# Performance work log

Hardware: AMD Instinct MI355X
Metric: run time of the kernel (lower is better)

Reference implementation:

```python
import math
import jax
import jax.numpy as jnp
from jax import lax

D_MODEL = 1024
BATCH = 8
SEQ = 2048
DEPTH = 4
DEC_BATCH = 128
DEC_SEQ = 4
PAST_LEN = 2048

HEAD_DIM = 64
A_GROUPS = 4
A_WIDTH = A_GROUPS * HEAD_DIM
A_CONV = 3
B_HEADS = 6
B_DK = HEAD_DIM
B_DV = HEAD_DIM
B_WIDTH = B_HEADS * B_DV
B_QKV = 2 * B_HEADS * B_DK + B_WIDTH
B_CONV = 4
GDN_CHUNK = 64
C_PAIRS = ((128, 1), (512, 4), (2048, 16))
C_HPG = 2
C_HEADS = len(C_PAIRS) * C_HPG
C_WIDTH = C_HEADS * HEAD_DIM
ATTN_BLOCK = 128
ROT_DIM = HEAD_DIM // 4
ROPE_THETA = 500000.0
MIX_WIDTH = A_WIDTH + B_WIDTH + C_WIDTH
EPS = 1e-6
NEG = -1e30
IN_SPLITS = (A_WIDTH, A_WIDTH, A_WIDTH, A_WIDTH,
             B_HEADS * B_DK, B_HEADS * B_DK, B_WIDTH, B_WIDTH, B_HEADS, B_HEADS,
             C_WIDTH, C_WIDTH, C_WIDTH, C_WIDTH)
IN_WIDTH = sum(IN_SPLITS)


def rmsnorm(x, w):
    xf = x.astype(jnp.float32)
    y = xf * lax.rsqrt(jnp.mean(xf * xf, axis=-1, keepdims=True) + EPS) * w.astype(jnp.float32)
    return y.astype(x.dtype)


def l2norm(x):
    return x * lax.rsqrt(jnp.sum(x * x, axis=-1, keepdims=True) + 1e-6)


def split_cols(u):
    out, start = [], 0
    for n in IN_SPLITS:
        out.append(u[..., start:start + n])
        start += n
    return out


def partial_rope(x, pos):
    half = ROT_DIM // 2
    inv_freq = ROPE_THETA ** (-jnp.arange(half, dtype=jnp.float32) * (2.0 / ROT_DIM))
    ang = pos.astype(jnp.float32)[:, None] * inv_freq[None, :]
    cos = jnp.cos(ang)[None, :, None, :]
    sin = jnp.sin(ang)[None, :, None, :]
    xf = x.astype(jnp.float32)
    x1, x2, rest = xf[..., :half], xf[..., half:ROT_DIM], xf[..., ROT_DIM:]
    return jnp.concatenate([x1 * cos - x2 * sin, x2 * cos + x1 * sin, rest], axis=-1).astype(x.dtype)


def causal_dwconv(x, buf, w):
    k_w = w.shape[0]
    t = x.shape[1]
    xp = jnp.concatenate([buf.astype(x.dtype), x], axis=1)
    y = xp[:, 0:t] * w[0]
    for j in range(1, k_w):
        y = y + xp[:, j:j + t] * w[j]
    return y, xp[:, -(k_w - 1):]


def gated_delta_rule(q, k, v, g, beta, s0):
    bsz, t, h, dk = k.shape
    dv = v.shape[-1]
    c = min(GDN_CHUNK, t)
    n = -(-t // c)
    pad = n * c - t

    def chunks(a):
        a = jnp.pad(a, [(0, 0), (0, pad)] + [(0, 0)] * (a.ndim - 2))
        a = a.reshape((bsz, n, c) + a.shape[2:])
        return jnp.moveaxis(a, 3, 1)

    qc, kc, vc, gc, bc = chunks(q), chunks(k), chunks(v), chunks(g), chunks(beta)
    gcum = jnp.cumsum(gc, axis=-1)
    tri = jnp.tril(jnp.ones((c, c), bool))
    strict = jnp.tril(jnp.ones((c, c), bool), -1)
    diff = gcum[..., :, None] - gcum[..., None, :]
    decay = jnp.where(tri, jnp.exp(jnp.where(tri, diff, 0.0)), 0.0)
    kb = kc * bc[..., None]
    lmat = jnp.where(strict, jnp.einsum('bhnid,bhnjd->bhnij', kb, kc) * decay, 0.0)
    eye = jnp.eye(c, dtype=jnp.float32)
    tinv = lax.linalg.triangular_solve(lmat + eye, jnp.broadcast_to(eye, lmat.shape),
                                       left_side=True, lower=True)
    u = tinv @ (vc * bc[..., None])
    w = tinv @ (kb * jnp.exp(gcum)[..., None])
    a_intra = jnp.einsum('bhnid,bhnjd->bhnij', qc, kc) * decay

    def step(s, xs):
        q_i, k_i, u_i, w_i, a_i, g_i = xs
        v_new = u_i - w_i @ s
        o = (q_i * jnp.exp(g_i)[..., None]) @ s + a_i @ v_new
        g_last = g_i[..., -1]
        s = s * jnp.exp(g_last)[..., None, None] + jnp.einsum(
            'bhcd,bhce->bhde', k_i * jnp.exp(g_last[..., None] - g_i)[..., None], v_new)
        return s, o

    xs = tuple(jnp.moveaxis(a, 2, 0) for a in (qc, kc, u, w, a_intra, gcum))
    s_fin, o = lax.scan(step, s0.astype(jnp.float32), xs)
    o = o.transpose(1, 0, 3, 2, 4).reshape(bsz, n * c, h, dv)[:, :t]
    return o, s_fin


def dilated_band_attention(q, k, v, dil, taps):
    bsz, t, h, d = q.shape
    ls = t // dil
    nb = -(-ls // ATTN_BLOCK)
    pad = nb * ATTN_BLOCK - ls

    def streams(a):
        a = a.reshape(bsz, ls, dil, h, d).transpose(0, 2, 1, 3, 4)
        a = jnp.pad(a, ((0, 0), (0, 0), (0, pad), (0, 0), (0, 0)))
        return a.reshape(bsz, dil, nb, ATTN_BLOCK, h, d).astype(jnp.float32)

    def with_prev(a):
        prev = jnp.pad(a[:, :, :-1], ((0, 0), (0, 0), (1, 0), (0, 0), (0, 0), (0, 0)))
        return jnp.concatenate([prev, a], axis=3)

    qs = streams(q)
    kk, vv = with_prev(streams(k)), with_prev(streams(v))
    s = jnp.einsum('brnqhd,brnkhd->brnqhk', qs, kk) * (HEAD_DIM ** -0.5)
    qi = jnp.arange(ATTN_BLOCK)[:, None]
    kj = jnp.arange(2 * ATTN_BLOCK)[None, :]
    dist = ATTN_BLOCK + qi - kj
    band = (dist >= 0) & (dist <= taps)
    blk = jnp.arange(nb)[:, None, None]
    valid = band[None] & ((blk > 0) | (kj >= ATTN_BLOCK)[None])
    s = jnp.where(valid[None, None, :, :, None, :], s, NEG)
    m = jnp.max(s, axis=-1, keepdims=True)
    p = jnp.exp(s - m)
    den = jnp.sum(p, axis=-1)
    o = jnp.einsum('brnqhk,brnkhd->brnqhd', p, vv) / den[..., None]
    lse = m[..., 0] + jnp.log(den)
    o = o.reshape(bsz, dil, nb * ATTN_BLOCK, h, d)[:, :, :ls].transpose(0, 2, 1, 3, 4).reshape(bsz, t, h, d)
    lse = lse.reshape(bsz, dil, nb * ATTN_BLOCK, h)[:, :, :ls].transpose(0, 2, 1, 3).reshape(bsz, t, h)
    return o, lse


def dilated_gather_attention(q, k, v, buf, dil, taps):
    bsz, td, h, d = q.shape
    lb = buf.shape[1]
    rel = jnp.arange(td)[:, None] - jnp.arange(taps + 1)[None, :] * dil
    in_new = rel >= 0
    idx_b = lb + rel
    valid = in_new | (idx_b >= 0)
    past = buf[:, jnp.clip(idx_b, 0, lb - 1)]
    ridx = jnp.clip(rel, 0, td - 1)
    sel = in_new[None, :, :, None, None]
    keys = jnp.where(sel, k[:, ridx], past[:, :, :, 0].astype(k.dtype)).astype(jnp.float32)
    vals = jnp.where(sel, v[:, ridx], past[:, :, :, 1].astype(v.dtype)).astype(jnp.float32)
    s = jnp.einsum('bqhd,bqkhd->bqhk', q.astype(jnp.float32), keys) * (HEAD_DIM ** -0.5)
    s = jnp.where(valid[None, :, None, :], s, NEG)
    m = jnp.max(s, axis=-1, keepdims=True)
    p = jnp.exp(s - m)
    den = jnp.sum(p, axis=-1)
    o = jnp.einsum('bqhk,bqkhd->bqhd', p, vals) / den[..., None]
    lse = m[..., 0] + jnp.log(den)
    return o, lse


def mixer_sublayer(hn, pos, buf_a, buf_b, s0, kv_bufs, w_in_l, w_out_l, conv_a_w_l, conv_b_w_l,
                   a_log_l, dt_bias_l, gdn_norm_w_l):
    bsz, t, _ = hn.shape
    u = hn @ w_in_l
    (a_x, a_cg, a_bg, a_z, b_q, b_k, b_v, b_z, b_a, b_b, c_q, c_k, c_v, c_z) = split_cols(u)

    a_conv, buf_a_new = causal_dwconv(a_cg * a_x, buf_a, conv_a_w_l)
    y_a = a_bg * a_conv * jax.nn.silu(a_z)

    qkv, buf_b_new = causal_dwconv(jnp.concatenate([b_q, b_k, b_v], axis=-1), buf_b, conv_b_w_l)
    qkv = jax.nn.silu(qkv).astype(jnp.float32)
    nqk = B_HEADS * B_DK
    gq = l2norm(qkv[..., :nqk].reshape(bsz, t, B_HEADS, B_DK)) * (B_DK ** -0.5)
    gk = l2norm(qkv[..., nqk:2 * nqk].reshape(bsz, t, B_HEADS, B_DK))
    gv = qkv[..., 2 * nqk:].reshape(bsz, t, B_HEADS, B_DV)
    g = -jnp.exp(a_log_l.astype(jnp.float32)) * jax.nn.softplus(
        b_a.astype(jnp.float32) + dt_bias_l.astype(jnp.float32))
    beta = jax.nn.sigmoid(b_b.astype(jnp.float32))
    o_b, s_new = gated_delta_rule(gq, gk, gv, g, beta, s0)
    y_b = rmsnorm(o_b, gdn_norm_w_l).reshape(bsz, t, B_WIDTH).astype(hn.dtype) * jax.nn.silu(b_z)

    cq = partial_rope(c_q.reshape(bsz, t, C_HEADS, HEAD_DIM), pos)
    ck = partial_rope(c_k.reshape(bsz, t, C_HEADS, HEAD_DIM), pos)
    cv = c_v.reshape(bsz, t, C_HEADS, HEAD_DIM)
    outs, lses, kv_new = [], [], []
    for gi, (win, dil) in enumerate(C_PAIRS):
        taps = win // dil
        qg = cq[:, :, gi * C_HPG:(gi + 1) * C_HPG]
        kg = ck[:, :, gi * C_HPG:(gi + 1) * C_HPG]
        vg = cv[:, :, gi * C_HPG:(gi + 1) * C_HPG]
        kv_rows = jnp.stack([kg, vg], axis=2)
        if kv_bufs is None:
            o, lse = dilated_band_attention(qg, kg, vg, dil, taps)
            kv_new.append(kv_rows[:, -min(win, t):])
        else:
            o, lse = dilated_gather_attention(qg, kg, vg, kv_bufs[gi], dil, taps)
            kv_new.append(kv_rows)
        outs.append(o)
        lses.append(lse)
    alpha = jax.nn.softmax(jnp.stack(lses, axis=2), axis=2)
    o_c = (jnp.stack(outs, axis=2) * alpha[..., None]).reshape(bsz, t, C_WIDTH).astype(hn.dtype)
    y_c = o_c * jax.nn.silu(c_z)

    mix = jnp.concatenate([y_a, y_b, y_c], axis=-1)
    return mix @ w_out_l, buf_a_new, buf_b_new, s_new, kv_new


def trunk(x, c, pos, conv_a_state, conv_b_state, gdn_state, kv_caches, w_in, w_out, w_ada, b_ada,
          norm_w, conv_a_w, conv_b_w, a_log, dt_bias, gdn_norm_w, final_norm_w, w_ada_final, b_ada_final):
    bsz = x.shape[0]
    new_a, new_b, new_g = [], [], []
    new_kv = [[] for _ in C_PAIRS]
    for l in range(DEPTH):
        if conv_a_state is None:
            buf_a = jnp.zeros((bsz, A_CONV - 1, A_WIDTH), x.dtype)
            buf_b = jnp.zeros((bsz, B_CONV - 1, B_QKV), x.dtype)
            s0 = jnp.zeros((bsz, B_HEADS, B_DK, B_DV), jnp.float32)
            kv_bufs = None
        else:
            buf_a = conv_a_state[l]
            buf_b = conv_b_state[l]
            s0 = gdn_state[l]
            kv_bufs = tuple(cc[l] for cc in kv_caches)
        shift, scale, gate = jnp.split(c @ w_ada[l] + b_ada[l], 3, axis=-1)
        hn = rmsnorm(x, norm_w[l]) * (1 + scale[:, None]) + shift[:, None]
        out, buf_a, buf_b, s_new, kv_rows = mixer_sublayer(
            hn, pos, buf_a, buf_b, s0, kv_bufs, w_in[l], w_out[l], conv_a_w[l], conv_b_w[l],
            a_log[l], dt_bias[l], gdn_norm_w[l])
        x = x + (1 + gate[:, None]) * out
        new_a.append(buf_a)
        new_b.append(buf_b)
        new_g.append(s_new)
        for gi in range(len(C_PAIRS)):
            new_kv[gi].append(kv_rows[gi])
    shift, scale = jnp.split(c @ w_ada_final + b_ada_final, 2, axis=-1)
    y = rmsnorm(x, final_norm_w) * (1 + scale[:, None]) + shift[:, None]
    return (y, jnp.stack(new_a), jnp.stack(new_b), jnp.stack(new_g),
            [jnp.stack(r) for r in new_kv])
# ... rest of the reference not shown
```

## Files before the change

kernel.hip:

```cpp
#include <hip/hip_runtime.h>
#include <cstdio>
#include <cstdint>
namespace pg8 {
#define PG8_LAS __attribute__((address_space(3)))
typedef unsigned short bf16_t;
typedef short bf16x8 __attribute__((ext_vector_type(8)));
typedef float f32x4 __attribute__((ext_vector_type(4)));
typedef unsigned u32x4 __attribute__((ext_vector_type(4)));
constexpr int BM = 256, BK = 64, HALF = 128, HTB = HALF * BK * 2  , STAGE_BYTES = 8 * HTB, NXCD = 8, WGM = 8;

__host__ __device__ __forceinline__ int lds_byte(int r, int c) { const int st = (r >> 4) * 2 + (c >> 5), rr = r & 15, cc = c & 31, ob = rr * 64 + cc * 2; return st * 1024 + (ob ^ (((ob >> 9) & 1) << 5)); }
__host__ __device__ __forceinline__ void stage_rc(int b, int& R, int& C) { const int st = b / 1024, sb = b % 1024, swz = sb ^ (((sb >> 9) & 1) << 5); R = (st >> 1) * 16 + swz / 64; C = (st & 1) * 32 + (swz % 64) / 2; }
__host__ __device__ __forceinline__ int perm32(int rho) { const int n = rho >> 4, i = rho & 15; return 8 * (i >> 2) + 4 * n + (i & 3); }

struct Unit { int pm, pn; };
struct Gemm { const bf16_t* A; const bf16_t* Bt; int M, N, K; };

struct StaticOrder {
    int nM, nN, nwg, G, c;
    __host__ __device__ void init(int M, int N, int G_, int c_) { nM = M / BM; nN = N / BM; nwg = nM * nN; G = G_; c = c_; }
    __host__ __device__ bool next(int i, Unit& u) const {
        const long L = (long)i * G + c; if (L >= nwg) return false;
        int wgid = (int)L; { const int q = nwg / NXCD, r = nwg % NXCD, xcd = wgid % NXCD, off = wgid / NXCD; wgid = (xcd < r ? xcd * (q + 1) : r * (q + 1) + (xcd - r) * q) + off; }
        const int nig = WGM * nN, gid = wgid / nig, fm = gid * WGM, gsz = (nM - fm) < WGM ? (nM - fm) : WGM;
// ... 405 lines not shown
        SYNC();
        if (w < 4) {
#pragma unroll 2
            for (int ss = 0; ss < 8; ++ss) { const int k0 = 256 * kq + 32 * ss + 8 * quad; float wv[8];
#pragma unroll
                for (int j = 0; j < 8; ++j) wv[j] = W[(size_t)(k0 + j) * ldw + l15];
                const bf16x8 bfr = __builtin_bit_cast(bf16x8, pack8(wv));
#pragma unroll
                for (int mt = 0; mt < 9; ++mt) acc[mt] = mfma16(lds_frag_a(cl, ADA_LDC, 16 * mt + l15, 32 * ss + 8 * quad), bfr, acc[mt]); } }
        SYNC();
    }
    if (w < 4) { const float bias = fin ? C.b_ada_final[n0 - 12288 + l15] : C.b_ada[n0 + l15]; float* MOD = WSP(float, WS_MOD);
#pragma unroll
        for (int mt = 0; mt < 9; ++mt)
#pragma unroll
            for (int r = 0; r < 4; ++r) { const int row = 16 * mt + 4 * quad + r; if (row < NBROW) MOD[(size_t)row * NMOD + n0 + l15] = acc[mt][r] + bias; } }
}
DEVFN void phase_p0a(const Ctx& C) {
    for (int g = C.cu; g < 224; g += C.ncu) adaln_group(C, g);
    LDSQ float* scr = (LDSQ float*)(C.lds + C.wave * 16384);
    const int gw = C.cu * 8 + C.wave, NGW = C.ncu * 8;
    bf16_t* WIN = WSP(bf16_t, WS_WIN); bf16_t* WOUT = WSP(bf16_t, WS_WOUT);
    constexpr int I_IN = 4 * 16 * 128, I_OUT = 4 * 16 * 32;
    for (int it = gw; it < I_IN + I_OUT; it += NGW) {
        int r = it;
        if (r < I_IN) { const int l = r / 2048, rr = r % 2048, kb = rr / 128, nb = rr % 128, nd = 32 * nb, ns = nd < 2560 ? nd : nd + 12;
            p0_transpose_item(C.w_in + (size_t)l * 1024 * IN_W, IN_W, ns, WIN + (size_t)l * 4096 * 1024, nd, 64 * kb, scr, C.lane); continue; }
        r -= I_IN;
        { const int l = r / 512, rr = r % 512, kb = rr / 32, nb = rr % 32;
            p0_transpose_item(C.w_out + (size_t)l * 1024 * 1024, 1024, 32 * nb, WOUT + (size_t)l * 1024 * 1024, 32 * nb, 64 * kb, scr, C.lane); }
    }
    const int gt = C.cu * 512 + C.tid, NGT = C.ncu * 512;
    bf16_t* WABT = WSP(bf16_t, WS_WAB);
    for (int i = gt; i < 4 * 16 * 1024; i += NGT) { const int l = i >> 14, j = (i >> 10) & 15, k = i & 1023; WABT[i] = (bf16_t)f2bf(j < 12 ? C.w_in[((size_t)l * 1024 + k) * IN_W + 2560 + j] : 0.f); }
    float* ROPE = WSP(float, WS_ROPE);
    for (int i = gt; i < 2052 * 8; i += NGT) { const int pos = i >> 3, j = i & 7;
        const float invf[8] = {1.0f, 0.1939227432012558f, 0.03760603070259094f, 0.007292664609849453f, 0.0014142135623842478f, 0.00027424818836152554f, 5.3182957344688475e-05f, 1.0313385246263351e-05f};
        float fr = 1.0f;
#pragma unroll
        for (int q = 0; q < 8; ++q) fr = (j == q) ? invf[q] : fr;
        const float ang = (float)pos * fr;
        const double a = (double)ang, tw = 6.283185307179586476925;
        const double kq = __builtin_floor(a / tw + 0.5); const float red = (float)(a - kq * tw);
        ROPE[pos * 16 + j] = FAST_COS(red); ROPE[pos * 16 + 8 + j] = FAST_SIN(red); }
}
DEVFN int brow_of(int m) { return m < M_P ? (m >> 11) : NBP + ((m - M_P) >> 2); }
DEVFN const float* xrow_l0(const Ctx& C, int m) { return m < M_P ? C.x_prompt + (size_t)m * 1024 : C.x_sample + (size_t)(m - M_P) * 1024; }
constexpr int NRM_LD = 1032;
DEVFN void phase_norm(const Ctx& C, int l) {
    const int gw = C.cu * 8 + C.wave, NGW = C.ncu * 8, lane = C.lane, quad = lane >> 4, l15 = lane & 15;
    const float* X = WSP(float, WS_X); bf16_t* HN = WSP(bf16_t, WS_HN); float* AB = WSP(float, WS_AB);
    const float* MOD = WSP(float, WS_MOD); const bf16_t* WABT = WSP(bf16_t, WS_WAB) + l * 16 * 1024;
    const f32x4* nw = (const f32x4*)(C.norm_w + l * 1024) + lane;
    LDSQ bf16_t* hl = (LDSQ bf16_t*)(C.lds + C.wave * (8 * NRM_LD * 2));
    for (int grp = gw; grp < M_T / 8; grp += NGW) {
        const int m0 = grp * 8;
        f32x4 gv[4], sv[4]; int cur = -1;
#pragma unroll 2
        for (int r = 0; r < 8; ++r) { const int m = m0 + r;
            const f32x4* xr = (const f32x4*)(l == 0 ? xrow_l0(C, m) : X + (size_t)m * 1024) + lane;
            f32x4 v[4]; float s = 0.f;
#pragma unroll
            for (int j = 0; j < 4; ++j) { v[j] = xr[64 * j]; s += (v[j].x * v[j].x + v[j].y * v[j].y) + (v[j].z * v[j].z + v[j].w * v[j].w); }
            const int br = brow_of(m);
            if (br != cur) { cur = br; const float* mod = MOD + (size_t)br * NMOD + l * 3072;
#pragma unroll
                for (int j = 0; j < 4; ++j) { sv[j] = ((const f32x4*)mod)[64 * j + lane]; gv[j] = nw[64 * j] * (((const f32x4*)(mod + 1024))[64 * j + lane] + 1.0f); } }
            const float rstd = RSQF(wave_sum(s) * (1.f / 1024.f) + 1e-6f);
            u32x2* o8 = (u32x2*)(HN + (size_t)m * 1024) + lane;
#pragma unroll
            for (int j = 0; j < 4; ++j) { const f32x4 y = v[j] * rstd * gv[j] + sv[j]; const u32x2 o = pack4(y); o8[64 * j] = o; *(LDSQ u32x2*)(hl + r * NRM_LD + 256 * j + 4 * lane) = o; } }
        WAVE_LDS_FENCE();
        f32x4 a0 = {0.f, 0.f, 0.f, 0.f}, a1 = a0, a2 = a0, a3 = a0;
#pragma unroll
        for (int s = 0; s < 32; s += 4) {
            a0 = mfma16(lds_frag_a(hl, NRM_LD, l15 & 7, 32 * s + 8 * quad), *(const bf16x8*)(WABT + l15 * 1024 + 32 * s + 8 * quad), a0);
            a1 = mfma16(lds_frag_a(hl, NRM_LD, l15 & 7, 32 * (s + 1) + 8 * quad), *(const bf16x8*)(WABT + l15 * 1024 + 32 * (s + 1) + 8 * quad), a1);
            a2 = mfma16(lds_frag_a(hl, NRM_LD, l15 & 7, 32 * (s + 2) + 8 * quad), *(const bf16x8*)(WABT + l15 * 1024 + 32 * (s + 2) + 8 * quad), a2);
            a3 = mfma16(lds_frag_a(hl, NRM_LD, l15 & 7, 32 * (s + 3) + 8 * quad), *(const bf16x8*)(WABT + l15 * 1024 + 32 * (s + 3) + 8 * quad), a3); }
        const f32x4 acc = (a0 + a1) + (a2 + a3);
        if (quad < 2 && l15 < 12) {
#pragma unroll
            for (int r = 0; r < 4; ++r) AB[(size_t)(m0 + 4 * quad + r) * 16 + l15] = acc[r]; }
        WAVE_LDS_FENCE();
    }
}
DEVFN void phase_final(const Ctx& C) {
    const int gw = C.cu * 8 + C.wave, NGW = C.ncu * 8;
    const float* X = WSP(float, WS_X); const float* MOD = WSP(float, WS_MOD);
    const f32x4* nw = (const f32x4*)C.final_norm_w + C.lane;
    for (int grp = gw; grp < M_T / 8; grp += NGW) {
        f32x4 gv[4], sv[4]; int cur = -1;
#pragma unroll 2
        for (int r = 0; r < 8; ++r) { const int m = grp * 8 + r;
            const f32x4* xr = (const f32x4*)(X + (size_t)m * 1024) + C.lane;
            f32x4 v[4]; float s = 0.f;
#pragma unroll
            for (int j = 0; j < 4; ++j) { v[j] = xr[64 * j]; s += (v[j].x * v[j].x + v[j].y * v[j].y) + (v[j].z * v[j].z + v[j].w * v[j].w); }
            const int br = brow_of(m);
            if (br != cur) { cur = br; const float* mod = MOD + (size_t)br * NMOD + 12288;
#pragma unroll
                for (int j = 0; j < 4; ++j) { sv[j] = ((const f32x4*)mod)[64 * j + C.lane]; gv[j] = nw[64 * j] * (((const f32x4*)(mod + 1024))[64 * j + C.lane] + 1.0f); } }
            const float rstd = RSQF(wave_sum(s) * (1.f / 1024.f) + 1e-6f);
            f32x4* o = (f32x4*)(C.outp + (m < M_P ? O_YP + (size_t)m * 1024 : O_YS + (size_t)(m - M_P) * 1024)) + C.lane;
#pragma unroll
            for (int j = 0; j < 4; ++j) o[64 * j] = v[j] * rstd * gv[j] + sv[j]; }
    }
}
DEVFN bf16x8 lds_frag(const LDSQ bf16_t* base, int ld, int row, int col) { return *(const LDSQ bf16x8*)(base + row * ld + col); }
DEVFN bf16x8 glb_frag(const bf16_t* base, int ld, int row, int col) { return *(const bf16x8*)(base + (size_t)row * ld + col); }
DEVFN bf16x8 zero_frag() { bf16x8 z = {0, 0, 0, 0, 0, 0, 0, 0}; return z; }
constexpr int LDP = 72;
constexpr float NEG_BIG = -1e30f;
DEVFN int inv_perm(int c) { return (c & 32) | (((c >> 2) & 3) << 3) | (((c >> 4) & 1) << 2) | (c & 3); }
DEVFN bf16x8 acc_pair_frag(f32x4 lo, f32x4 hi) { const u32x4 u = {pk2(lo.x, lo.y), pk2(lo.z, lo.w), pk2(hi.x, hi.y), pk2(hi.z, hi.w)}; return __builtin_bit_cast(bf16x8, u); }

DEVFN void conv_a_item(const Ctx& C, int l, int item) {
    const bf16_t* U = WSP(bf16_t, WS_U); bf16_t* MIX = WSP(bf16_t, WS_MIX);
    const int rl = C.tid >> 5, ch = (C.tid & 31) * 8;
    float w[3][8];
#pragma unroll
    for (int j = 0; j < 3; ++j)
#pragma unroll
        for (int e = 0; e < 8; ++e) w[j][e] = C.conv_a_w[(l * 3 + j) * 256 + ch + e];
    for (int pass = 0; pass < 4; ++pass) {
        const int m = item * 64 + pass * 16 + rl;
        const bool smp = m >= M_P; const int b = smp ? (m - M_P) >> 2 : m >> 11, t = smp ? (m - M_P) & 3 : m & 2047;
        float P[3][8];
#pragma unroll
        for (int j = 0; j < 3; ++j) { const int tt = t - 2 + j;
            if (tt >= 0) { const size_t r = (size_t)(m - 2 + j) * NU; float a[8], c[8];
                unpack8(*(const u32x4*)(U + r + UC_AX + ch), a); unpack8(*(const u32x4*)(U + r + UC_ACG + ch), c);
#pragma unroll
                for (int e = 0; e < 8; ++e) P[j][e] = a[e] * c[e]; }
            else if (smp) { const float* s = C.st_conv_a + ((size_t)(l * NBS + b) * 2 + (tt + 2)) * 256 + ch;
#pragma unroll
                for (int e = 0; e < 8; ++e) P[j][e] = s[e]; }
            else {
#pragma unroll
                for (int e = 0; e < 8; ++e) P[j][e] = 0.f; } }
        float bg[8], z[8], y[8];
        unpack8(*(const u32x4*)(U + (size_t)m * NU + UC_ABG + ch), bg); unpack8(*(const u32x4*)(U + (size_t)m * NU + UC_AZ + ch), z);
#pragma unroll
        for (int e = 0; e < 8; ++e) y[e] = bg[e] * (w[0][e] * P[0][e] + w[1][e] * P[1][e] + w[2][e] * P[2][e]) * silu_f(z[e]);
        *(u32x4*)(MIX + (size_t)m * 1024 + ch) = pack8(y);
        const int last = smp ? 4 : 2048;
        if (t >= last - 2) { float* o = C.outp + (smp ? O_CAS + ((size_t)(l * NBS + b) * 2 + (t - 2)) * 256 : O_CAP + ((size_t)(l * NBP + b) * 2 + (t - 2046)) * 256) + ch;
// ... 348 lines not shown
    den += shfl_xor_f(den, 16); den += shfl_xor_f(den, 32);
    const float inv = 1.0f / den;
    const int tq = (128 * n + qi) * dil + r; const size_t mrow = (size_t)b * 2048 + tq;
#pragma unroll
    for (int dt = 0; dt < 4; ++dt) { f32x4 acc = {0.f, 0.f, 0.f, 0.f};
#pragma unroll
        for (int pr = 0; pr < 5; ++pr) { const int ta = 2 * pr, tb = 2 * pr + 1;
            const u32x2 plo = pack4(st[ta]); u32x2 phi = {0u, 0u}; if (tb < 9) phi = pack4(st[tb < 9 ? tb : 8]);
            const u32x4 bu = {plo.x, plo.y, phi.x, phi.y};
            const LDSQ bf16_t* vr = VT + (16 * dt + l15) * VTP + 4 * quad;
            const u32x2 alo = *(const LDSQ u32x2*)(vr + 16 * (w + ta)), ahi = *(const LDSQ u32x2*)(vr + 16 * (w + tb));
            const u32x4 au = {alo.x, alo.y, ahi.x, ahi.y};
            acc = mfma16(__builtin_bit_cast(bf16x8, au), __builtin_bit_cast(bf16x8, bu), acc); }
        *(u32x2*)(OC + mrow * 384 + hh * 64 + 16 * dt + 4 * quad) = pack4(acc * inv); }
    if (quad == 0) LSE[mrow * 8 + hh] = mx + LOGF(den);
    SYNC();
}

constexpr int AS_NEW = 0  , AS_Q = 12288  , AS_CMB = 18432  , AS_O = 55296  , AS_L = 61440  ;
DEVFN void attn_sample_b(const Ctx& C, int l, int b) {
    const bf16_t* U = WSP(bf16_t, WS_U); const float* ROPE = WSP(float, WS_ROPE); bf16_t* MIX = WSP(bf16_t, WS_MIX);
    LDSQ float* NEW = (LDSQ float*)(C.lds + AS_NEW); LDSQ float* Qs = (LDSQ float*)(C.lds + AS_Q); LDSQ float* CMB = (LDSQ float*)(C.lds + AS_CMB);
    LDSQ float* OS = (LDSQ float*)(C.lds + AS_O); LDSQ float* LS = (LDSQ float*)(C.lds + AS_L);
    const int lane = C.lane, w = C.wave;
#pragma unroll 1
    for (int g = 0; g < 3; ++g) {
        const int i2 = C.tid >> 7, e0 = (C.tid & 127) * 2; const size_t m = M_P + 4 * b + i2; const int pos = 2048 + i2;
        float* orow = C.outp + (g == 0 ? O_K128S : g == 1 ? O_K512S : O_K2048S) + ((size_t)(l * NBS + b) * 4 + i2) * 256;
#pragma unroll
        for (int k2 = 0; k2 < 2; ++k2) { const int e = e0 + k2, kvs = e >> 7, h2 = (e >> 6) & 1, d = e & 63; const int hh = 2 * g + h2;
            const bf16_t* ur = U + m * NU + (kvs ? UC_CV : UC_CK) + hh * 64; float val = bf2f(ur[d]);
            if (!kvs && d < 16) { const int f = d & 7; const float cs = ROPE[pos * 16 + f], sn = ROPE[pos * 16 + 8 + f];
                val = d < 8 ? val * cs - bf2f(ur[d + 8]) * sn : val * cs + bf2f(ur[d - 8]) * sn; }
            NEW[(g * 4 + i2) * 256 + e] = val; orow[e] = val; }
        const int h2 = (C.tid >> 6) & 1, d = C.tid & 63, hh = 2 * g + h2; const bf16_t* ur = U + m * NU + UC_CQ + hh * 64; float val = bf2f(ur[d]);
        if (d < 16) { const int f = d & 7; const float cs = ROPE[pos * 16 + f], sn = ROPE[pos * 16 + 8 + f];
            val = d < 8 ? val * cs - bf2f(ur[d + 8]) * sn : val * cs + bf2f(ur[d - 8]) * sn; }
        Qs[(g * 4 + i2) * 128 + h2 * 64 + d] = val * 0.125f;
    }
    SYNC();
    const int i = w & 3, half = w >> 2;
#pragma unroll 1
    for (int g = 0; g < 3; ++g) {
        const int dil = g == 0 ? 1 : g == 1 ? 4 : 16, lb = g == 0 ? 128 : g == 1 ? 512 : 2048;
        const float* cache = (g == 0 ? C.kv128 : g == 1 ? C.kv512 : C.kv2048) + (size_t)(l * NBS + b) * lb * 256;
        const f32x4 q4 = *(const LDSQ f32x4*)(Qs + (g * 4 + i) * 128 + (lane & 31) * 4);
        float mrun = NEG_BIG, den = 0.f; f32x4 o4 = {0.f, 0.f, 0.f, 0.f};
        const int jn = (dil == 1) ? i + 1 : 1;
#define AS_STEP(x4) do { float part = (lane < 32) ? (q4.x * (x4).x + q4.y * (x4).y) + (q4.z * (x4).z + q4.w * (x4).w) : 0.f; \
        part += shfl_xor_f(part, 1); part += shfl_xor_f(part, 2); part += shfl_xor_f(part, 4); part += shfl_xor_f(part, 8); \
        const float s_ = shfl_f(part, lane & 31); const float mn_ = fmaxf(mrun, s_); const float sc_ = EXPF(mrun - mn_), p_ = EXPF(s_ - mn_); \
        den = den * sc_ + p_; o4 = o4 * sc_ + (x4) * p_; mrun = mn_; } while (0)
        if (half == 0) { for (int j = 0; j < jn; ++j) { const f32x4 x4 = *(const LDSQ f32x4*)(NEW + (g * 4 + i - j * dil) * 256 + lane * 4); AS_STEP(x4); } }
        const int j0 = half == 0 ? jn : 65, j1 = half == 0 ? 65 : 129;
        for (int j = j0; j < j1; j += 16) { f32x4 xb[16];
#pragma unroll
            for (int u = 0; u < 16; ++u) { const int jj = (j + u < j1) ? j + u : j1 - 1; xb[u] = *(const f32x4*)(cache + (size_t)(lb + i - jj * dil) * 256 + lane * 4); }
#pragma unroll
            for (int u = 0; u < 16; ++u) if (j + u < j1) AS_STEP(xb[u]); }
#undef AS_STEP
        { LDSQ float* cm = CMB + ((g * 8 + w) * 64 + lane) * 6; cm[0] = mrun; cm[1] = den; cm[2] = o4.x; cm[3] = o4.y; cm[4] = o4.z; cm[5] = o4.w; }
    }
    SYNC();
    if (half == 0 && lane >= 32) {
#pragma unroll 1
        for (int g = 0; g < 3; ++g) { const LDSQ float* c1 = CMB + ((g * 8 + w) * 64 + lane) * 6; const LDSQ float* c2 = CMB + ((g * 8 + w + 4) * 64 + lane) * 6;
            const float m1 = c1[0], d1 = c1[1], m2 = c2[0], d2 = c2[1]; const f32x4 o1 = {c1[2], c1[3], c1[4], c1[5]}, o2 = {c2[2], c2[3], c2[4], c2[5]};
            const float mm = fmaxf(m1, m2), a1 = EXPF(m1 - mm), a2 = EXPF(m2 - mm); const float dt = d1 * a1 + d2 * a2; const f32x4 o = (o1 * a1 + o2 * a2) * (1.0f / dt);
            const int h2 = (lane >> 4) & 1, hh = 2 * g + h2;
            *(LDSQ f32x4*)(OS + i * 384 + hh * 64 + (lane & 15) * 4) = o; if ((lane & 15) == 0) LS[i * 6 + hh] = mm + LOGF(dt); } }
    SYNC();
    for (int p = 0; p < 3; ++p) { const int idx = C.tid + 512 * p, i2 = idx / 384, c = idx % 384, hh = c >> 6, g = hh >> 1, hp = hh & 1; const size_t m = M_P + 4 * b + i2;
        const float l0 = LS[i2 * 6 + hp], l1 = LS[i2 * 6 + 2 + hp], l2 = LS[i2 * 6 + 4 + hp]; const float mx = fmaxf(l0, fmaxf(l1, l2));
        const float e0 = EXPF(l0 - mx), e1 = EXPF(l1 - mx), e2 = EXPF(l2 - mx); const float alpha = (g == 0 ? e0 : g == 1 ? e1 : e2) / (e0 + e1 + e2);
        const float z = bf2f(U[m * NU + UC_CZ + c]);
        MIX[m * 1024 + 640 + c] = (bf16_t)f2bf(OS[i2 * 384 + c] * alpha * silu_f(z)); }
    SYNC();
}

DEVFN void merge_item(const Ctx& C, int item) {
    const bf16_t* U = WSP(bf16_t, WS_U); const bf16_t* OC = WSP(bf16_t, WS_OC); const float* LSE = WSP(float, WS_LSE); bf16_t* MIX = WSP(bf16_t, WS_MIX);
    for (int p = 0; p < 3; ++p) { const int idx = C.tid + 512 * p, rl = idx / 48, c = idx % 48; const size_t m = (size_t)item * 32 + rl;
        const int hh = c >> 3, g = hh >> 1, hp = hh & 1;
        const float l0 = LSE[m * 8 + hp], l1 = LSE[m * 8 + 2 + hp], l2 = LSE[m * 8 + 4 + hp]; const float mx = fmaxf(l0, fmaxf(l1, l2));
        const float e0 = EXPF(l0 - mx), e1 = EXPF(l1 - mx), e2 = EXPF(l2 - mx); const float alpha = (g == 0 ? e0 : g == 1 ? e1 : e2) / (e0 + e1 + e2);
        float o[8], z[8]; unpack8(*(const u32x4*)(OC + m * 384 + 8 * c), o); unpack8(*(const u32x4*)(U + m * NU + UC_CZ + 8 * c), z);
#pragma unroll
        for (int e = 0; e < 8; ++e) o[e] = o[e] * alpha * silu_f(z[e]);
        *(u32x4*)(MIX + m * 1024 + 640 + 8 * c) = pack8(o); }
}

constexpr int N_PREP = 1536, N_ATTP = 768, N_ATTS = 128, N_CONVA = 264;
#ifndef DBL
#define DBL 0
#endif
DEVFN void phase_mid(const Ctx& C0, int l, bool second = false) {
    if (!second || DBL == 3 || DBL == 4) { const Ctx C = relaunder(C0);
        if (C.ncu == 256) { const int xcd = C.cu >> 5, j = C.cu & 31; for (int k = 0; k < 6; ++k) gdn_prep_item(C, l, (xcd + 8 * k) * 32 + j); }
        else for (int it = C.cu; it < N_PREP; it += C.ncu) gdn_prep_item(C, l, it); }
    if (!second || DBL == 3 || DBL == 5) { const Ctx C = relaunder(C0); for (int it = C.cu; it < N_ATTP; it += C.ncu) attn_prompt_unit(C, l, it); }
}
constexpr int N_SCAN = 48, N_GS = 96, N_MERGE = 512;
#define QUEUE_LOOP(qword, total, body) do { const Ctx C = relaunder(C0); for (;;) { \
        if (C.tid == 0) *(volatile LDSQ int*)(C.lds + LDS_QIDX) = (int)QUEUE_PULL(qword); SYNC(); const int it = *(volatile LDSQ int*)(C.lds + LDS_QIDX); SYNC(); \
        if (it >= (total)) break; body; } } while (0)
DEVFN void phase_scan(const Ctx& C0, int l, bool second = false) {
    const bool split = C0.ncu > N_SCAN;
    const bool xl = C0.ncu == 256; const bool is_scan = xl ? (C0.cu & 31) < 6 : (C0.cu < N_SCAN || !split);
    if (is_scan && (!second || DBL == 8 || DBL == 9)) { const Ctx C = relaunder(C0);
        if (xl) gdn_scan_unit(C, l, (C.cu >> 5) + 8 * (C.cu & 31)); else for (int u = C.cu; u < N_SCAN; u += C.ncu) gdn_scan_unit(C, l, u); }
    if ((xl ? !is_scan : (C0.cu >= N_SCAN || !split)) && (!second || DBL == 8 || DBL == 10)) { unsigned* qw = (unsigned*)(C0.wsp + WS_CTL) + CW_QUEUE + (l * 2 + (second ? 1 : 0)) * 4 * 64;
        QUEUE_LOOP(qw, N_ATTS, attn_sample_b(C, l, it));
        QUEUE_LOOP(qw + 64, N_GS, gdn_sample_item(C, l, it * 8 + C.wave, (LDSQ float*)(C.lds + C.wave * 512)));
        QUEUE_LOOP(qw + 128, N_CONVA, conv_a_item(C, l, it));
        QUEUE_LOOP(qw + 192, N_MERGE, merge_item(C, it)); }
}
constexpr int SG_A = 0  , SG_B = 18432  ;
struct SEpiU { bf16_t* U;
    DEVMFN void operator()(int row, int col, f32x4 v) const { *(u32x2*)(U + (size_t)(M_P + row) * NU + col) = pack4(v); } };
struct SEpiRes { const float* base; float* X; const float* gate0;
    DEVMFN void operator()(int row, int col, f32x4 v) const { const f32x4 bv = *(const f32x4*)(base + (size_t)row * 1024 + col), gv = *(const f32x4*)(gate0 + (size_t)(NBP + (row >> 2)) * NMOD + col);
        *(f32x4*)(X + (size_t)(M_P + row) * 1024 + col) = bv + (gv + 1.0f) * v; } };
template <class Epi> DEVFN void sgemm_unit(const Ctx& C, const bf16_t* A, const bf16_t* Bt, int tm, int tn, const Epi& E) {
    const int lane = C.lane, quad = lane >> 4, l15 = lane & 15, w = C.wave, wm = w & 1, wn = w >> 1;
    const int lr = C.tid >> 3, c8 = (C.tid & 7) * 8;
    const bf16_t* ga = A + (size_t)(64 * tm + lr) * 1024 + c8; const bf16_t* gb0 = Bt + (size_t)(128 * tn + lr) * 1024 + c8; const bf16_t* gb1 = gb0 + (size_t)64 * 1024;
    LDSQ bf16_t* As = (LDSQ bf16_t*)(C.lds + SG_A); LDSQ bf16_t* Bs = (LDSQ bf16_t*)(C.lds + SG_B);
    f32x4 acc[2][2];
#pragma unroll
    for (int mi = 0; mi < 2; ++mi)
#pragma unroll
        for (int ni = 0; ni < 2; ++ni) acc[mi][ni] = (f32x4){0.f, 0.f, 0.f, 0.f};
    u32x4 ra = *(const u32x4*)ga, rb0 = *(const u32x4*)gb0, rb1 = *(const u32x4*)gb1;
    *(LDSQ u32x4*)(As + lr * LDP + c8) = ra; *(LDSQ u32x4*)(Bs + lr * LDP + c8) = rb0; *(LDSQ u32x4*)(Bs + (64 + lr) * LDP + c8) = rb1;
    ra = *(const u32x4*)(ga + 64); rb0 = *(const u32x4*)(gb0 + 64); rb1 = *(const u32x4*)(gb1 + 64);
    SYNC();
#pragma unroll 1
    for (int c = 0; c < 16; ++c) {
        LDSQ bf16_t* Ac = As + (c & 1) * 4608; LDSQ bf16_t* Bc = Bs + (c & 1) * 9216;
        if (c + 1 < 16) { LDSQ bf16_t* An = As + ((c + 1) & 1) * 4608; LDSQ bf16_t* Bn = Bs + ((c + 1) & 1) * 9216;
            *(LDSQ u32x4*)(An + lr * LDP + c8) = ra; *(LDSQ u32x4*)(Bn + lr * LDP + c8) = rb0; *(LDSQ u32x4*)(Bn + (64 + lr) * LDP + c8) = rb1; }
        if (c + 2 < 16) { ra = *(const u32x4*)(ga + 64 * (c + 2)); rb0 = *(const u32x4*)(gb0 + 64 * (c + 2)); rb1 = *(const u32x4*)(gb1 + 64 * (c + 2)); }
#pragma unroll
        for (int s = 0; s < 2; ++s) { bf16x8 af[2], bfr[2];
#pragma unroll
            for (int mi = 0; mi < 2; ++mi) af[mi] = lds_frag(Ac, LDP, 32 * wm + 16 * mi + l15, 32 * s + 8 * quad);
#pragma unroll
            for (int ni = 0; ni < 2; ++ni) bfr[ni] = lds_frag(Bc, LDP, 32 * wn + 16 * ni + l15, 32 * s + 8 * quad);
#pragma unroll
            for (int mi = 0; mi < 2; ++mi)
#pragma unroll
                for (int ni = 0; ni < 2; ++ni) acc[mi][ni] = mfma16(bfr[ni], af[mi], acc[mi][ni]); }
        SYNC();
    }
#pragma unroll
    for (int mi = 0; mi < 2; ++mi)
#pragma unroll
        for (int ni = 0; ni < 2; ++ni) E(64 * tm + 32 * wm + 16 * mi + l15, 128 * tn + 32 * wn + 16 * ni + 4 * quad, acc[mi][ni]);
}
constexpr int NWAVES = 8;
constexpr int RING_BYTES = LDS_MISC, MISC_OFF = RING_BYTES + 320, LDS_BYTES = 159744;
constexpr int CW_BAR = 4096;
#ifndef DBL
#define DBL 0
#endif
#define GRID_BAR() xcd_barrier(bar)

__device__ __forceinline__ Ctx fresh_ctx(const Args* ap, LDSQ unsigned char* lds) {
    Ctx C; int tid = threadIdx.x; asm volatile("" : "+v"(tid));
    C.tid = tid; C.lane = tid & 63; C.wave = __builtin_amdgcn_readfirstlane(tid >> 6);
    C.ncu = gridDim.x; { const int bx = blockIdx.x; C.cu = (C.ncu % 8 == 0) ? (bx % 8) * (C.ncu / 8) + bx / 8 : bx; }
    C.lds = lds; C.a = ap; return C;
}
template <int L> __device__ __forceinline__ void layer_body(const Args* ap, LDSQ unsigned char* lds, const XcdBarrier& bar) {
        { const Ctx C = fresh_ctx(ap, lds); phase_norm(C, L); }
#if DBL == 1
        GRID_BAR(); { const Ctx C = fresh_ctx(ap, lds); phase_norm(C, L); }
#endif
        GRID_BAR();
        { const Ctx C = fresh_ctx(ap, lds);
            { const SEpiU SE{WSP(bf16_t, WS_U)};
                for (int u = C.cu; u < 256; u += C.ncu) sgemm_unit(C, WSP(bf16_t, WS_HN) + (size_t)M_P * 1024, WSP(bf16_t, WS_WIN) + (size_t)L * 4096 * 1024, u & 7, u >> 3, SE); }
            pg8::Gemm g{WSP(bf16_t, WS_HN), WSP(bf16_t, WS_WIN) + (size_t)L * 4096 * 1024, M_P, NU, 1024}; pg8::StaticOrder S; S.init(M_P, NU, C.ncu, (int)blockIdx.x);
            pg8::EpiU E{WSP(bf16_t, WS_U), NU};
            pg8::gemm_phase<pg8::EpiU, pg8::StaticOrder, true, true>(C.lds, g, S, E);
#if DBL == 2
            GRID_BAR(); pg8::gemm_phase<pg8::EpiU, pg8::StaticOrder, true, true>(C.lds, g, S, E);
#endif
        }
        GRID_BAR();
        { const Ctx C = fresh_ctx(ap, lds); phase_mid(C, L); }
#if DBL >= 3 && DBL <= 7
        GRID_BAR(); { const Ctx C = fresh_ctx(ap, lds); phase_mid(C, L, true); }
#endif
        GRID_BAR();
        { const Ctx C = fresh_ctx(ap, lds); phase_scan(C, L); }
#if DBL >= 8 && DBL <= 10
        GRID_BAR(); { const Ctx C = fresh_ctx(ap, lds); phase_scan(C, L, true); }
#endif
        GRID_BAR();
        { const Ctx C = fresh_ctx(ap, lds);
            const float* X = WSP(float, WS_X);
            { const SEpiRes SE{L == 0 ? C.x_sample : X + (size_t)M_P * 1024, WSP(float, WS_X), WSP(float, WS_MOD) + L * 3072 + 2048};
                for (int u = C.ncu - 1 - C.cu; u < 64; u += C.ncu) sgemm_unit(C, WSP(bf16_t, WS_MIX) + (size_t)M_P * 1024, WSP(bf16_t, WS_WOUT) + (size_t)L * 1024 * 1024, u & 7, u >> 3, SE); }
            pg8::Gemm g{WSP(bf16_t, WS_MIX), WSP(bf16_t, WS_WOUT) + (size_t)L * 1024 * 1024, M_P, 1024, 1024}; pg8::StaticOrder S; S.init(M_P, 1024, C.ncu, (int)blockIdx.x);
            pg8::EpiRes E{L == 0 ? C.x_prompt : X, L == 0 ? C.x_sample : X + (size_t)M_P * 1024, WSP(float, WS_X), WSP(float, WS_MOD) + L * 3072 + 2048};
#if DBL == 13
            { pg8::EpiRes E2 = E; E2.X = WSP(float, WS_U); pg8::gemm_phase<pg8::EpiRes, pg8::StaticOrder, true, true>(C.lds, g, S, E2); GRID_BAR(); }
#endif
            pg8::gemm_phase<pg8::EpiRes, pg8::StaticOrder, true, true>(C.lds, g, S, E);
        }
        GRID_BAR();
    }

__global__ void __launch_bounds__(NWAVES * 64, 2) mega_fwd(Args args) {
    extern __shared__ __attribute__((aligned(16))) unsigned char lds_raw[];
    Ctx C;
    C.lds = (LDSQ unsigned char*)lds_raw;
    C.tid = threadIdx.x; C.lane = C.tid & 63; C.wave = __builtin_amdgcn_readfirstlane(C.tid >> 6);
    C.ncu = gridDim.x; { const int bx = blockIdx.x; C.cu = (C.ncu % 8 == 0) ? (bx % 8) * (C.ncu / 8) + bx / 8 : bx; }
    C.a = &args;
    volatile LDSQ unsigned* MISC = (volatile LDSQ unsigned*)(C.lds + MISC_OFF);
    for (int u = C.tid; u < (LDS_BYTES - RING_BYTES) / 4; u += NWAVES * 64) ((LDSQ unsigned*)(C.lds + RING_BYTES))[u] = 0u;
    __syncthreads();
    unsigned* ctl = (unsigned*)(C.wsp + WS_CTL);
    XcdBarrier bar = xcd_barrier_post(ctl + CW_BAR, MISC + 8);

    phase_p0a(C);
#if DBL == 11
    GRID_BAR(); phase_p0a(C);
#endif
    GRID_BAR();
    layer_body<0>(&args, C.lds, bar); layer_body<1>(&args, C.lds, bar); layer_body<2>(&args, C.lds, bar); layer_body<3>(&args, C.lds, bar);
    { const Ctx C2 = fresh_ctx(&args, C.lds); phase_final(C2); }
#if DBL == 14
    { const Ctx C2 = fresh_ctx(&args, C.lds); phase_final(C2); }
#endif
}

extern "C" void kernel_launch(void* const* d_in, const int* in_sizes, int n_in, void* d_out, int out_size, void* d_ws, size_t ws_size, hipStream_t stream) {
    static int grid = 0;
    if (grid == 0) {
        if (n_in != 23 || out_size != (int)O_END || ws_size < WS_END) { fprintf(stderr, "kernel_launch: unexpected shapes: n_in %d out %d ws %zu\n", n_in, out_size, ws_size); grid = -1; return; }
        int dev = 0, cus = 0, per_cu = 0;
        if (hipGetDevice(&dev) != hipSuccess || hipDeviceGetAttribute(&cus, hipDeviceAttributeMultiprocessorCount, dev) != hipSuccess) { grid = -1; return; }
        if (hipFuncSetAttribute((const void*)mega_fwd, hipFuncAttributeMaxDynamicSharedMemorySize, LDS_BYTES) != hipSuccess) { fprintf(stderr, "kernel_launch: hipFuncSetAttribute failed\n"); grid = -1; return; }
        if (hipOccupancyMaxActiveBlocksPerMultiprocessor(&per_cu, (const void*)mega_fwd, NWAVES * 64, LDS_BYTES) != hipSuccess || per_cu < 1) { fprintf(stderr, "kernel_launch: occupancy query says %d\n", per_cu); }
        (void)hipGetLastError();
        grid = cus;
    }
// ... 8 lines not shown
```

Measured before the change: 1.886 ms.

## Balance norm row groups across waves and batch sliding-window sample attention dot products

```diff
diff --git a/kernel.hip b/kernel.hip
--- a/kernel.hip
+++ b/kernel.hip
@@ -481,12 +481,13 @@
     const float* X = WSP(float, WS_X); bf16_t* HN = WSP(bf16_t, WS_HN); float* AB = WSP(float, WS_AB);
     const float* MOD = WSP(float, WS_MOD); const bf16_t* WABT = WSP(bf16_t, WS_WAB) + l * 16 * 1024;
     const f32x4* nw = (const f32x4*)(C.norm_w + l * 1024) + lane;
-    LDSQ bf16_t* hl = (LDSQ bf16_t*)(C.lds + C.wave * (8 * NRM_LD * 2));
-    for (int grp = gw; grp < M_T / 8; grp += NGW) {
-        const int m0 = grp * 8;
+    LDSQ bf16_t* hl = (LDSQ bf16_t*)(C.lds + C.wave * (9 * NRM_LD * 2));
+    const bool even = NGW == 2048; const int ngrp = even ? NGW : M_T / 8;
+    for (int grp = gw; grp < ngrp; grp += NGW) {
+        const int m0 = even ? grp * 8 + (grp < 512 ? grp : 512) : grp * 8, nrow = even && grp < 512 ? 9 : 8;
         f32x4 gv[4], sv[4]; int cur = -1;
 #pragma unroll 2
-        for (int r = 0; r < 8; ++r) { const int m = m0 + r;
+        for (int r = 0; r < nrow; ++r) { const int m = m0 + r;
             const f32x4* xr = (const f32x4*)(l == 0 ? xrow_l0(C, m) : X + (size_t)m * 1024) + lane;
             f32x4 v[4]; float s = 0.f;
 #pragma unroll
@@ -500,17 +501,17 @@
 #pragma unroll
             for (int j = 0; j < 4; ++j) { const f32x4 y = v[j] * rstd * gv[j] + sv[j]; const u32x2 o = pack4(y); o8[64 * j] = o; *(LDSQ u32x2*)(hl + r * NRM_LD + 256 * j + 4 * lane) = o; } }
         WAVE_LDS_FENCE();
-        f32x4 a0 = {0.f, 0.f, 0.f, 0.f}, a1 = a0, a2 = a0, a3 = a0;
+        f32x4 a0 = {0.f, 0.f, 0.f, 0.f}, a1 = a0, a2 = a0, a3 = a0; const int rsel = l15 < nrow ? l15 : nrow - 1;
 #pragma unroll
         for (int s = 0; s < 32; s += 4) {
-            a0 = mfma16(lds_frag_a(hl, NRM_LD, l15 & 7, 32 * s + 8 * quad), *(const bf16x8*)(WABT + l15 * 1024 + 32 * s + 8 * quad), a0);
-            a1 = mfma16(lds_frag_a(hl, NRM_LD, l15 & 7, 32 * (s + 1) + 8 * quad), *(const bf16x8*)(WABT + l15 * 1024 + 32 * (s + 1) + 8 * quad), a1);
-            a2 = mfma16(lds_frag_a(hl, NRM_LD, l15 & 7, 32 * (s + 2) + 8 * quad), *(const bf16x8*)(WABT + l15 * 1024 + 32 * (s + 2) + 8 * quad), a2);
-            a3 = mfma16(lds_frag_a(hl, NRM_LD, l15 & 7, 32 * (s + 3) + 8 * quad), *(const bf16x8*)(WABT + l15 * 1024 + 32 * (s + 3) + 8 * quad), a3); }
+            a0 = mfma16(lds_frag_a(hl, NRM_LD, rsel, 32 * s + 8 * quad), *(const bf16x8*)(WABT + l15 * 1024 + 32 * s + 8 * quad), a0);
+            a1 = mfma16(lds_frag_a(hl, NRM_LD, rsel, 32 * (s + 1) + 8 * quad), *(const bf16x8*)(WABT + l15 * 1024 + 32 * (s + 1) + 8 * quad), a1);
+            a2 = mfma16(lds_frag_a(hl, NRM_LD, rsel, 32 * (s + 2) + 8 * quad), *(const bf16x8*)(WABT + l15 * 1024 + 32 * (s + 2) + 8 * quad), a2);
+            a3 = mfma16(lds_frag_a(hl, NRM_LD, rsel, 32 * (s + 3) + 8 * quad), *(const bf16x8*)(WABT + l15 * 1024 + 32 * (s + 3) + 8 * quad), a3); }
         const f32x4 acc = (a0 + a1) + (a2 + a3);
-        if (quad < 2 && l15 < 12) {
-#pragma unroll
-            for (int r = 0; r < 4; ++r) AB[(size_t)(m0 + 4 * quad + r) * 16 + l15] = acc[r]; }
+        if (l15 < 12) {
+#pragma unroll
+            for (int r = 0; r < 4; ++r) if (4 * quad + r < nrow) AB[(size_t)(m0 + 4 * quad + r) * 16 + l15] = acc[r]; }
         WAVE_LDS_FENCE();
     }
 }
@@ -518,10 +519,12 @@
     const int gw = C.cu * 8 + C.wave, NGW = C.ncu * 8;
     const float* X = WSP(float, WS_X); const float* MOD = WSP(float, WS_MOD);
     const f32x4* nw = (const f32x4*)C.final_norm_w + C.lane;
-    for (int grp = gw; grp < M_T / 8; grp += NGW) {
+    const bool even = NGW == 2048; const int ngrp = even ? NGW : M_T / 8;
+    for (int grp = gw; grp < ngrp; grp += NGW) {
+        const int m0 = even ? grp * 8 + (grp < 512 ? grp : 512) : grp * 8, nrow = even && grp < 512 ? 9 : 8;
         f32x4 gv[4], sv[4]; int cur = -1;
 #pragma unroll 2
-        for (int r = 0; r < 8; ++r) { const int m = grp * 8 + r;
+        for (int r = 0; r < nrow; ++r) { const int m = m0 + r;
             const f32x4* xr = (const f32x4*)(X + (size_t)m * 1024) + C.lane;
             f32x4 v[4]; float s = 0.f;
 #pragma unroll
@@ -976,13 +979,31 @@
         const float s_ = shfl_f(part, lane & 31); const float mn_ = fmaxf(mrun, s_); const float sc_ = EXPF(mrun - mn_), p_ = EXPF(s_ - mn_); \
         den = den * sc_ + p_; o4 = o4 * sc_ + (x4) * p_; mrun = mn_; } while (0)
         if (half == 0) { for (int j = 0; j < jn; ++j) { const f32x4 x4 = *(const LDSQ f32x4*)(NEW + (g * 4 + i - j * dil) * 256 + lane * 4); AS_STEP(x4); } }
+#undef AS_STEP
         const int j0 = half == 0 ? jn : 65, j1 = half == 0 ? 65 : 129;
-        for (int j = j0; j < j1; j += 16) { f32x4 xb[16];
-#pragma unroll
-            for (int u = 0; u < 16; ++u) { const int jj = (j + u < j1) ? j + u : j1 - 1; xb[u] = *(const f32x4*)(cache + (size_t)(lb + i - jj * dil) * 256 + lane * 4); }
-#pragma unroll
-            for (int u = 0; u < 16; ++u) if (j + u < j1) AS_STEP(xb[u]); }
-#undef AS_STEP
+        const float* rbase = cache + (size_t)(lb + i) * 256 + lane * 4; const int c16 = lane & 15, gsel = lane & 16;
+#define AS_LOAD(X, jb) do { _Pragma("unroll") for (int u = 0; u < 16; ++u) { const int jj = ((jb) + u < j1) ? (jb) + u : j1 - 1; (X)[u] = *(const f32x4*)(rbase - (size_t)jj * dil * 256); } } while (0)
+#define AS_BATCH(X, jb) do { float pt[16]; \
+        _Pragma("unroll") for (int u = 0; u < 16; ++u) pt[u] = (q4.x * (X)[u].x + q4.y * (X)[u].y) + (q4.z * (X)[u].z + q4.w * (X)[u].w); \
+        _Pragma("unroll") for (int u = 0; u < 8; ++u) { const float keep = (c16 & 8) ? pt[u + 8] : pt[u], send = (c16 & 8) ? pt[u] : pt[u + 8]; pt[u] = keep + shfl_xor_f(send, 8); } \
+        _Pragma("unroll") for (int u = 0; u < 4; ++u) { const float keep = (c16 & 4) ? pt[u + 4] : pt[u], send = (c16 & 4) ? pt[u] : pt[u + 4]; pt[u] = keep + shfl_xor_f(send, 4); } \
+        _Pragma("unroll") for (int u = 0; u < 2; ++u) { const float keep = (c16 & 2) ? pt[u + 2] : pt[u], send = (c16 & 2) ? pt[u] : pt[u + 2]; pt[u] = keep + shfl_xor_f(send, 2); } \
+        { const float keep = (c16 & 1) ? pt[1] : pt[0], send = (c16 & 1) ? pt[0] : pt[1]; pt[0] = keep + shfl_xor_f(send, 1); } \
+        const bool kval = (jb) + c16 < j1; float s_ = kval ? pt[0] : NEG_BIG; float bm = s_; \
+        bm = fmaxf(bm, shfl_xor_f(bm, 1)); bm = fmaxf(bm, shfl_xor_f(bm, 2)); bm = fmaxf(bm, shfl_xor_f(bm, 4)); bm = fmaxf(bm, shfl_xor_f(bm, 8)); \
+        const float mn_ = fmaxf(mrun, bm), sc_ = EXPF(mrun - mn_), p_ = kval ? EXPF(s_ - mn_) : 0.f; float bs = p_; \
+        bs += shfl_xor_f(bs, 1); bs += shfl_xor_f(bs, 2); bs += shfl_xor_f(bs, 4); bs += shfl_xor_f(bs, 8); \
+        den = den * sc_ + bs; mrun = mn_; const float scv = shfl_f(sc_, lane & 31); o4 = o4 * scv; \
+        _Pragma("unroll") for (int u = 0; u < 16; ++u) { const float pu = shfl_f(p_, gsel + u); o4 = o4 + (X)[u] * pu; } } while (0)
+        { f32x4 xa[16], xc[16];
+            AS_LOAD(xa, j0);
+            AS_LOAD(xc, j0 + 16); AS_BATCH(xa, j0);
+            AS_LOAD(xa, j0 + 32); AS_BATCH(xc, j0 + 16);
+            AS_LOAD(xc, j0 + 48); AS_BATCH(xa, j0 + 32);
+            AS_BATCH(xc, j0 + 48); }
+#undef AS_LOAD
+#undef AS_BATCH
+        mrun = shfl_f(mrun, lane & 31); den = shfl_f(den, lane & 31);
         { LDSQ float* cm = CMB + ((g * 8 + w) * 64 + lane) * 6; cm[0] = mrun; cm[1] = den; cm[2] = o4.x; cm[3] = o4.y; cm[4] = o4.z; cm[5] = o4.w; }
     }
     SYNC();
@@ -1025,7 +1046,7 @@
     if (!second || DBL == 3 || DBL == 5) { const Ctx C = relaunder(C0); for (int it = C.cu; it < N_ATTP; it += C.ncu) attn_prompt_unit(C, l, it); }
 }
 constexpr int N_SCAN = 48, N_GS = 96, N_MERGE = 512;
-#define QUEUE_LOOP(qword, total, body) do { const Ctx C = relaunder(C0); for (;;) { \
+#define QUEUE_LOOP(qword, total, body) do { for (;;) { const Ctx C = relaunder(C0);        \
         if (C.tid == 0) *(volatile LDSQ int*)(C.lds + LDS_QIDX) = (int)QUEUE_PULL(qword); SYNC(); const int it = *(volatile LDSQ int*)(C.lds + LDS_QIDX); SYNC(); \
         if (it >= (total)) break; body; } } while (0)
 DEVFN void phase_scan(const Ctx& C0, int l, bool second = false) {
@@ -1033,11 +1054,11 @@
     const bool xl = C0.ncu == 256; const bool is_scan = xl ? (C0.cu & 31) < 6 : (C0.cu < N_SCAN || !split);
     if (is_scan && (!second || DBL == 8 || DBL == 9)) { const Ctx C = relaunder(C0);
         if (xl) gdn_scan_unit(C, l, (C.cu >> 5) + 8 * (C.cu & 31)); else for (int u = C.cu; u < N_SCAN; u += C.ncu) gdn_scan_unit(C, l, u); }
-    if ((xl ? !is_scan : (C0.cu >= N_SCAN || !split)) && (!second || DBL == 8 || DBL == 10)) { unsigned* qw = (unsigned*)(C0.wsp + WS_CTL) + CW_QUEUE + (l * 2 + (second ? 1 : 0)) * 4 * 64;
-        QUEUE_LOOP(qw, N_ATTS, attn_sample_b(C, l, it));
-        QUEUE_LOOP(qw + 64, N_GS, gdn_sample_item(C, l, it * 8 + C.wave, (LDSQ float*)(C.lds + C.wave * 512)));
-        QUEUE_LOOP(qw + 128, N_CONVA, conv_a_item(C, l, it));
-        QUEUE_LOOP(qw + 192, N_MERGE, merge_item(C, it)); }
+    if ((xl ? !is_scan : (C0.cu >= N_SCAN || !split)) && (!second || DBL == 8 || DBL == 10 || (DBL >= 15 && DBL <= 18))) { unsigned* qw = (unsigned*)(C0.wsp + WS_CTL) + CW_QUEUE + (l * 2 + (second ? 1 : 0)) * 4 * 64;
+        if (!second || DBL == 8 || DBL == 10 || DBL == 15) QUEUE_LOOP(qw, N_ATTS, attn_sample_b(C, l, it));
+        if (!second || DBL == 8 || DBL == 10 || DBL == 16) QUEUE_LOOP(qw + 64, N_GS, gdn_sample_item(C, l, it * 8 + C.wave, (LDSQ float*)(C.lds + C.wave * 512)));
+        if (!second || DBL == 8 || DBL == 10 || DBL == 17) QUEUE_LOOP(qw + 128, N_CONVA, conv_a_item(C, l, it));
+        if (!second || DBL == 8 || DBL == 10 || DBL == 18) QUEUE_LOOP(qw + 192, N_MERGE, merge_item(C, it)); }
 }
 constexpr int SG_A = 0  , SG_B = 18432  ;
 struct SEpiU { bf16_t* U;
@@ -1119,7 +1140,7 @@
 #endif
         GRID_BAR();
         { const Ctx C = fresh_ctx(ap, lds); phase_scan(C, L); }
-#if DBL >= 8 && DBL <= 10
+#if (DBL >= 8 && DBL <= 10) || (DBL >= 15 && DBL <= 18)
         GRID_BAR(); { const Ctx C = fresh_ctx(ap, lds); phase_scan(C, L, true); }
 #endif
         GRID_BAR();
```

Result: faster. 1.828 ms (-3.1%).
